# Performance work log

Measured on AMD Instinct MI355X. Metric: run time of the kernel, lower is better.

## Reference

```python
"""Hybrid bidirectional encoder layer (Hymba-style parallel head groups).

One layer computes x + RMSNorm_post( W_out [ hyena_group * silu(g_h) ; swa_group * silu(g_a) ] ).
Both head groups read RMSNorm_pre(x) through ONE combined input projection.
  hyena group : order-2 Hyena with a two-sided (bidirectional) implicit long filter, FFT convolution
  swa group   : windowed (+-128) grouped-query attention, ALiBi distance penalty, learned per-head sink
Inputs:  x (BATCH, SEQ, D_MODEL) float32, plus per-layer parameters stacked on a leading DEPTH axis.
Output:  (BATCH, SEQ, D_MODEL).
"""
import math
import jax, jax.numpy as jnp
from jax import lax
import numpy as np

D_MODEL = 1024
BATCH = 32
SEQ = 2048
DEPTH = 1

D_MIX = D_MODEL
D_HYENA = D_MIX // 2
D_ATTN = D_MIX - D_HYENA
N_HEADS = 8
HEAD_DIM = D_ATTN // N_HEADS
N_KV_HEADS = 2
Q_PER_KV = N_HEADS // N_KV_HEADS
KV_DIM = N_KV_HEADS * HEAD_DIM
WINDOW = 128
BLOCK = 128
SHORT_CONV = 3
FILTER_ORDER = 64
N_BANDS = 16
POS_EMB_DIM = 1 + 2 * N_BANDS
DECAY_TARGET = 1e-2
FAST_DECAY_PCT = 0.3
SLOW_DECAY_PCT = 1.5
RMS_EPS = 1e-6
NEG_INF = -1e30
D_IN = 3 * D_HYENA + D_HYENA + D_ATTN + 2 * KV_DIM + D_ATTN


def rmsnorm(x, g):
    xf = x.astype(jnp.float32)
    xf = xf * lax.rsqrt(jnp.mean(xf * xf, axis=-1, keepdims=True) + RMS_EPS)
    return (xf * g.astype(jnp.float32)).astype(x.dtype)


def short_conv(u, w, b):
    L = u.shape[1]
    half = SHORT_CONV // 2
    up = jnp.pad(u, ((0, 0), (half, SHORT_CONV - 1 - half), (0, 0)))
    y = up[:, 0:L] * w[0]
    for j in range(1, SHORT_CONV):
        y = y + up[:, j:j + L] * w[j]
    return y + b


def hyena_filter(L, w_f1, b_f1, w_f2, b_f2, w_f3, b_f3, w_f4, sin_freq):
    """Two-sided implicit filter laid out for a circular conv of length 2L: (2L, D_HYENA) float32."""
    f32 = jnp.float32
    t_np = np.arange(L, dtype=np.float32)
    t_norm_np = t_np / np.float32(max(L - 1, 1))
    w_np = np.float32(2.0 * math.pi) * t_np / np.float32(L)
    bands_np = np.linspace(1e-4, N_BANDS - 1, N_BANDS).astype(np.float32)
    ang_np = w_np[:, None] * bands_np[None, :]
    z = jnp.asarray(np.concatenate([t_norm_np[:, None], np.cos(ang_np), -np.sin(ang_np)], axis=-1))
    fr = sin_freq.astype(f32)
    h = jnp.sin(fr[0] * (z @ w_f1.astype(f32) + b_f1.astype(f32)))
    h = jnp.sin(fr[1] * (h @ w_f2.astype(f32) + b_f2.astype(f32)))
    h = jnp.sin(fr[2] * (h @ w_f3.astype(f32) + b_f3.astype(f32)))
    h = (h @ w_f4.astype(f32)).reshape(L, 2, D_HYENA)
    min_decay = math.log(DECAY_TARGET) / SLOW_DECAY_PCT
    max_decay = math.log(DECAY_TARGET) / FAST_DECAY_PCT
    deltas_np = np.abs(np.linspace(min_decay, max_decay, D_HYENA)).astype(np.float32)
    decay = jnp.asarray(np.exp(-t_norm_np[:, None] * deltas_np[None, :]).astype(np.float32))
    h = h * decay[:, None, :]
    h_fwd = h[:, 0, :]
    h_bwd = h[1:, 1, :]
    k = jnp.concatenate([h_fwd, jnp.zeros((1, D_HYENA), f32), h_bwd[::-1]], axis=0)
    return k * lax.rsqrt(jnp.sum(k * k, axis=0, keepdims=True) + 1e-12)


def hyena_mixer(u3, w_short, b_short, filt, hyena_d):
    L = u3.shape[1]
    uc = short_conv(u3, w_short, b_short)
    x0 = uc[..., :D_HYENA]
    x1 = uc[..., D_HYENA:2 * D_HYENA]
    v = uc[..., 2 * D_HYENA:]
    v = (v * x1).astype(jnp.float32)
    vf = jnp.fft.rfft(v, n=2 * L, axis=1)
    kf = jnp.fft.rfft(filt, axis=0)
    y = jnp.fft.irfft(vf * kf[None], n=2 * L, axis=1)[:, :L]
    y = (y + v * hyena_d.astype(jnp.float32)).astype(u3.dtype)
    return y * x0


def alibi_slopes_np():
    return np.exp2(-8.0 * np.arange(1, N_HEADS + 1, dtype=np.float32) / N_HEADS).astype(np.float32)


def windowed_attention(q, k, v, sink):
    B, L, _ = q.shape
    nb = L // BLOCK
    span = BLOCK + 2 * WINDOW
    scale = HEAD_DIM ** -0.5
    q5 = (q * scale).reshape(B, L, N_KV_HEADS, Q_PER_KV, HEAD_DIM)
    pad = ((0, 0), (WINDOW, WINDOW), (0, 0), (0, 0))
    k_pad = jnp.pad(k.reshape(B, L, N_KV_HEADS, HEAD_DIM), pad)
    v_pad = jnp.pad(v.reshape(B, L, N_KV_HEADS, HEAD_DIM), pad)
    slope = jnp.asarray(alibi_slopes_np().reshape(N_KV_HEADS, Q_PER_KV))
    sink_f = sink.astype(jnp.float32).reshape(N_KV_HEADS, Q_PER_KV)
    sk = sink_f[None, :, :, None]
    outs = []
    for i in range(nb):
        start = i * BLOCK
        qb = q5[:, start:start + BLOCK]
        kb = k_pad[:, start:start + span]
        vb = v_pad[:, start:start + span]
        q_pos = start + np.arange(BLOCK)
        k_pos = start - WINDOW + np.arange(span)
        rel_np = np.abs(k_pos[None, :] - q_pos[:, None])
        valid = jnp.asarray((rel_np <= WINDOW) & (k_pos >= 0)[None, :] & (k_pos < L)[None, :])
        rel = jnp.asarray(rel_np.astype(np.float32))
        s = jnp.einsum('bqkgd,bskd->bkgqs', qb, kb).astype(jnp.float32)
        s = s - slope[None, :, :, None, None] * rel
        s = jnp.where(valid, s, NEG_INF)
        m = jnp.maximum(jnp.max(s, axis=-1), sk)
        p = jnp.exp(s - m[..., None])
        den = jnp.sum(p, axis=-1) + jnp.exp(sk - m)
        o = jnp.einsum('bkgqs,bskd->bqkgd', p.astype(vb.dtype), vb)
        outs.append(o / jnp.transpose(den, (0, 3, 1, 2))[..., None].astype(o.dtype))
    out = jnp.concatenate(outs, axis=1)
    return out.reshape(B, L, D_ATTN)


def setup_inputs(seed: int = 0) -> dict:
    key = jax.random.key(seed)
    ks = jax.random.split(key, 20)
    nrm = jax.random.normal
    f32 = jnp.float32
    return {
        "x": nrm(ks[0], (BATCH, SEQ, D_MODEL), f32),
        "pre_g": 1.0 + 0.05 * nrm(ks[1], (DEPTH, D_MODEL), f32),
        "w_in": nrm(ks[2], (DEPTH, D_MODEL, D_IN), f32) * D_MODEL ** -0.5,
        "w_short": nrm(ks[3], (DEPTH, SHORT_CONV, 3 * D_HYENA), f32) * SHORT_CONV ** -0.5,
        "b_short": 0.02 * nrm(ks[4], (DEPTH, 3 * D_HYENA), f32),
        "w_f1": nrm(ks[5], (DEPTH, POS_EMB_DIM, FILTER_ORDER), f32) * POS_EMB_DIM ** -0.5,
        "b_f1": 0.1 * nrm(ks[6], (DEPTH, FILTER_ORDER), f32),
        "w_f2": nrm(ks[7], (DEPTH, FILTER_ORDER, FILTER_ORDER), f32) * FILTER_ORDER ** -0.5,
        "b_f2": 0.1 * nrm(ks[8], (DEPTH, FILTER_ORDER), f32),
        "w_f3": nrm(ks[9], (DEPTH, FILTER_ORDER, FILTER_ORDER), f32) * FILTER_ORDER ** -0.5,
        "b_f3": 0.1 * nrm(ks[10], (DEPTH, FILTER_ORDER), f32),
        "w_f4": nrm(ks[11], (DEPTH, FILTER_ORDER, 2 * D_HYENA), f32) * FILTER_ORDER ** -0.5,
        "sin_freq": 1.0 + 0.1 * nrm(ks[12], (DEPTH, 3, FILTER_ORDER), f32),
        "hyena_d": nrm(ks[13], (DEPTH, D_HYENA), f32),
        "attn_sink": 0.5 * nrm(ks[14], (DEPTH, N_HEADS), f32),
        "w_out": nrm(ks[15], (DEPTH, D_MIX, D_MODEL), f32) * D_MIX ** -0.5,
        "post_g": 1.0 + 0.05 * nrm(ks[16], (DEPTH, D_MODEL), f32),
    }


def reference(x, pre_g, w_in, w_short, b_short, w_f1, b_f1, w_f2, b_f2, w_f3, b_f3,
              w_f4, sin_freq, hyena_d, attn_sink, w_out, post_g):
    L = x.shape[1]
    o_hg = 3 * D_HYENA
    o_q = o_hg + D_HYENA
    o_k = o_q + D_ATTN
    o_v = o_k + KV_DIM
    o_ag = o_v + KV_DIM
    for l in range(DEPTH):
        h = rmsnorm(x, pre_g[l])
        z = h @ w_in[l]
        u_h, g_h = z[..., :o_hg], z[..., o_hg:o_q]
        q, k, v = z[..., o_q:o_k], z[..., o_k:o_v], z[..., o_v:o_ag]
        g_a = z[..., o_ag:]
        filt = hyena_filter(L, w_f1[l], b_f1[l], w_f2[l], b_f2[l], w_f3[l], b_f3[l],
                            w_f4[l], sin_freq[l])
        y_h = hyena_mixer(u_h, w_short[l], b_short[l], filt, hyena_d[l]) * jax.nn.silu(g_h)
        y_a = windowed_attention(q, k, v, attn_sink[l]) * jax.nn.silu(g_a)
        y = jnp.concatenate([y_h, y_a], axis=-1) @ w_out[l]
        x = x + rmsnorm(y, post_g[l])
    return x
```

## Files before the change

kernel.hip:

```cpp
#include <hip/hip_runtime.h>
#include <hip/hip_cooperative_groups.h>
#include <cstdio>
#include <cstdint>
namespace cg = cooperative_groups;

#define RPT_P0 1
#define RPT_P1 1
#define RPT_HY 1
#define RPT_AT 1
#define RPT_P3 1
#ifndef MK_N_LAUNCHES
#define MK_N_LAUNCHES 1
#endif

namespace pg8 {
#define PG8_LAS __attribute__((address_space(3)))
typedef unsigned short bf16_t;
typedef short bf16x8 __attribute__((ext_vector_type(8)));
typedef float f32x4 __attribute__((ext_vector_type(4)));
typedef unsigned u32x4 __attribute__((ext_vector_type(4)));
constexpr int BM = 256, BK = 64, HALF = 128, HTB = HALF * BK * 2  , STAGE_BYTES = 8 * HTB, NXCD = 8, WGM = 8;

__host__ __device__ __forceinline__ int lds_byte(int r, int c) { const int st = (r >> 4) * 2 + (c >> 5), rr = r & 15, cc = c & 31, ob = rr * 64 + cc * 2; return st * 1024 + (ob ^ (((ob >> 9) & 1) << 5)); }
__host__ __device__ __forceinline__ void stage_rc(int b, int& R, int& C) { const int st = b / 1024, sb = b % 1024, swz = sb ^ (((sb >> 9) & 1) << 5); R = (st >> 1) * 16 + swz / 64; C = (st & 1) * 32 + (swz % 64) / 2; }
__host__ __device__ __forceinline__ int perm32(int rho) { const int n = rho >> 4, i = rho & 15; return 8 * (i >> 2) + 4 * n + (i & 3); }

struct Unit { int pm, pn; };
struct Gemm { const bf16_t* A; const bf16_t* Bt; int M, N, K; };

struct StaticOrder {
    int nM, nN, nwg, G, c;
    __host__ __device__ void init(int M, int N, int G_, int c_) { nM = M / BM; nN = N / BM; nwg = nM * nN; G = G_; c = c_; }
    __host__ __device__ bool next(int i, Unit& u) const {
        const long L = (long)i * G + c; if (L >= nwg) return false;
        int wgid = (int)L; { const int q = nwg / NXCD, r = nwg % NXCD, xcd = wgid % NXCD, off = wgid / NXCD; wgid = (xcd < r ? xcd * (q + 1) : r * (q + 1) + (xcd - r) * q) + off; }
        const int nig = WGM * nN, gid = wgid / nig, fm = gid * WGM, gsz = (nM - fm) < WGM ? (nM - fm) : WGM;
        u.pm = fm + ((wgid % nig) % gsz); u.pn = (wgid % nig) / gsz; return true;
    }
    __device__ __forceinline__ void a_ready(const Unit&) const {}
    __device__ __forceinline__ void done(const Unit&) const {}
};
struct PanelOrder {
    int pm, ntn;
    __device__ bool next(int i, Unit& u) const { if (i >= ntn) return false; u.pm = pm; u.pn = i; return true; }
    __device__ __forceinline__ void a_ready(const Unit&) const {}
    __device__ __forceinline__ void done(const Unit&) const {}
};

typedef float f32x2 __attribute__((ext_vector_type(2))); typedef __bf16 bf16x2_t __attribute__((ext_vector_type(2)));
__device__ __forceinline__ unsigned cvt_pk_bf16(float lo, float hi) { f32x2 v = {lo, hi}; bf16x2_t b = __builtin_convertvector(v, bf16x2_t); return __builtin_bit_cast(unsigned, b); }
__device__ __forceinline__ float silu_f(float v) { return v * __builtin_amdgcn_rcpf(1.0f + __expf(-v)); }
__device__ __forceinline__ f32x4 silu4(f32x4 v) { return (f32x4){silu_f(v[0]), silu_f(v[1]), silu_f(v[2]), silu_f(v[3])}; }

struct EpiZT {
    static constexpr bool PERM = true, AFTER_DRAIN = false;
    bf16_t* O; int ldc;
    __device__ __forceinline__ void operator()(const f32x4 (&acc)[2][2][4][2], const Unit& u, int wr, int wc, int fr, int fq) const {
        const int row0 = u.pm * BM + wr * 64 + fr, col0 = u.pn * BM + wc * 32 + 8 * fq; const bool act = (u.pm >= 6);
#pragma unroll
        for (int ai = 0; ai < 2; ++ai)
#pragma unroll
            for (int m = 0; m < 4; ++m) { bf16_t* rowp = O + (size_t)(row0 + ai * HALF + m * 16) * ldc + col0;
#pragma unroll
                for (int bj = 0; bj < 2; ++bj) { f32x4 v0 = acc[ai][bj][m][0], v1 = acc[ai][bj][m][1];
                    if (act) { v0 = silu4(v0); v1 = silu4(v1); }
                    u32x4 w; w.x = cvt_pk_bf16(v0[0], v0[1]); w.y = cvt_pk_bf16(v0[2], v0[3]); w.z = cvt_pk_bf16(v1[0], v1[1]); w.w = cvt_pk_bf16(v1[2], v1[3]);
                    *(u32x4*)(rowp + bj * HALF) = w; } }
    }
};
struct EpiZA {
    static constexpr bool PERM = true, AFTER_DRAIN = false;
    bf16_t* O; int ldc; float qscale;
    __device__ __forceinline__ void operator()(const f32x4 (&acc)[2][2][4][2], const Unit& u, int wr, int wc, int fr, int fq) const {
        const int row0 = u.pm * BM + wr * 64 + fr, col0 = u.pn * BM + wc * 32 + 8 * fq; const bool act = (u.pn >= 3); const float sc = (u.pn < 2) ? qscale : 1.0f;
#pragma unroll
        for (int ai = 0; ai < 2; ++ai)
#pragma unroll
            for (int m = 0; m < 4; ++m) { bf16_t* rowp = O + (size_t)(row0 + ai * HALF + m * 16) * ldc + col0;
#pragma unroll
                for (int bj = 0; bj < 2; ++bj) { f32x4 v0 = acc[ai][bj][m][0], v1 = acc[ai][bj][m][1];
                    if (act) { v0 = silu4(v0); v1 = silu4(v1); }
                    v0 = v0 * sc; v1 = v1 * sc;
                    u32x4 w; w.x = cvt_pk_bf16(v0[0], v0[1]); w.y = cvt_pk_bf16(v0[2], v0[3]); w.z = cvt_pk_bf16(v1[0], v1[1]); w.w = cvt_pk_bf16(v1[2], v1[3]);
                    *(u32x4*)(rowp + bj * HALF) = w; } }
    }
};
struct EpiY {
    static constexpr bool PERM = true, AFTER_DRAIN = false;
    bf16_t* O; int ldc; float* SS;
    __device__ __forceinline__ void operator()(const f32x4 (&acc)[2][2][4][2], const Unit& u, int wr, int wc, int fr_in, int fq) const {
        int fr = fr_in; asm volatile("" : "+v"(fr));
        const int row0 = u.pm * BM + wr * 64 + fr, col0 = u.pn * BM + wc * 32 + 8 * fq;
#pragma unroll
// ... 250 lines not shown
    __syncthreads();
    {
        float a = 0.f;
#pragma unroll 3
        for (int k = 0; k < 33; ++k) a += zs[k] * F.w_f1()[k * 64 + lane];
        a += F.b_f1()[lane];
        zs[64 + lane] = sin_rev(F.sin_freq()[lane] * a);
    }
    __syncthreads();
    {
        float a = 0.f;
#pragma unroll 4
        for (int k = 0; k < 64; ++k) a += zs[64 + k] * F.w_f2()[k * 64 + lane];
        a += F.b_f2()[lane];
        zs[128 + lane] = sin_rev(F.sin_freq()[64 + lane] * a);
    }
    __syncthreads();
    {
        float a = 0.f;
#pragma unroll 4
        for (int k = 0; k < 64; ++k) a += zs[128 + k] * F.w_f3()[k * 64 + lane];
        a += F.b_f3()[lane];
        zs[192 + lane] = sin_rev(F.sin_freq()[128 + lane] * a);
    }
    __syncthreads();
    {
        float a[16];
#pragma unroll
        for (int j = 0; j < 16; ++j) a[j] = 0.f;
#pragma unroll 2
        for (int k = 0; k < 64; ++k) { const float hk = zs[192 + k]; const float* wr = F.w_f4() + (size_t)k * 1024 + lane;
#pragma unroll
            for (int j = 0; j < 16; ++j) a[j] += hk * wr[64 * j]; }
        const double min_decay = -4.605170185988091 / 1.5, max_decay = -4.605170185988091 / 0.3;
#pragma unroll
        for (int j = 0; j < 16; ++j) { const int col = lane + 64 * j, c = col & 511;
            double dl = min_decay + (double)c * ((max_decay - min_decay) / 511.0); if (c == 511) dl = max_decay;
            const float delta = (float)(dl < 0 ? -dl : dl);
            fo[col] = a[j] * expf(-(tn * delta)); }
    }
    __syncthreads();
    {
        const int tid = F.tid;
#pragma unroll
        for (int cc = 0; cc < 2; ++cc) { const int col = tid + 512 * cc; float v[8];
#pragma unroll
            for (int p = 0; p < 8; ++p) v[p] = *(const LAS float*)(F.lds + p * 16384 + 4096 + col * 4);
            f32x4* dst = (f32x4*)(F.FRAW() + (size_t)col * SEQ + 8 * item);
            dst[0] = (f32x4){v[0], v[1], v[2], v[3]}; dst[1] = (f32x4){v[4], v[5], v[6], v[7]}; }
    }
    __syncthreads();
}
__device__ __forceinline__ void p0_prologue(Frame& F) {
    LAS float* scr = (LAS float*)(F.lds + F.wave * 16384);
    const int gw = F.vcu * NWAVES + F.wave, NGW = F.G * NWAVES;
    constexpr int I1 = (DMODEL / 64) * (NIN / 32), I2 = (DMODEL / 64) * (DMODEL / 32);
    for (int it = gw; it < I1 + I2; it += NGW) {
        if (it < I1) p0_transpose_item(F.w_in(), DMODEL, NIN, F.W1T(), F.pre_g(), scr, it, F.lane);
        else p0_transpose_item(F.w_out(), DMODEL, DMODEL, F.W2T(), nullptr, scr, it - I1, F.lane);
    }
    for (int m4 = gw; m4 < MTOK / 4; m4 += NGW) rms_rows4_to_bf16(F.x() + (size_t)m4 * 4 * DMODEL, F.XN() + (size_t)m4 * 4 * DMODEL, F.lane);
    __syncthreads();
    for (int it = F.vcu; it < SEQ / 8; it += F.G) p0_filter_item(F, it);
}

constexpr int HY_CS = 8256;
constexpr int HY_TBL = 0, HY_VB = 8 * HY_CS;
constexpr int HY_VSTR = 2064;
constexpr int HY_SCW = 32 * 132 * 4;
static_assert(HY_VB + 32 * HY_VSTR <= LDS_BYTES && 8 * HY_SCW <= LDS_BYTES, "hyena LDS map");

__device__ __forceinline__ void conv8(float (&o)[8], const v4u c, float left, float right, float w0, float w1, float w2, float bias) {
    float e[10]; e[0] = left; e[9] = right;
    e[1] = bflo(c.x); e[2] = bfhi(c.x); e[3] = bflo(c.y); e[4] = bfhi(c.y); e[5] = bflo(c.z); e[6] = bfhi(c.z); e[7] = bflo(c.w); e[8] = bfhi(c.w);
#pragma unroll
    for (int j = 0; j < 8; ++j) o[j] = ((e[j] * w0 + e[j + 1] * w1) + e[j + 2] * w2) + bias;
}

__device__ __forceinline__ void hyena_unit(Frame& F, int c) {
    int tid = F.tid; asm volatile("" : "+v"(tid));
    const int lane = tid & 63, wave = F.wave, r = lane & 31, h = lane >> 5;
    LAS unsigned char* lds = F.lds;
    __syncthreads();
    {
        const float* ff = F.FRAW() + (size_t)c * SEQ; const float* fb = F.FRAW() + (size_t)(DHY + c) * SEQ;
        float rv[8]; float ssq = 0.f;
#pragma unroll
        for (int j = 0; j < 8; ++j) { const int n = tid + 512 * j; float v = 0.f;
            if (n <= 2047) v = ff[2047 - n]; else if (n <= 4094) v = fb[n - 2047];
            rv[j] = v; ssq += v * v; }
        ssq = wave_sum(ssq);
        LAS float* red = (LAS float*)(lds + HY_VB);
        if (lane == 0) red[wave] = ssq;
        __syncthreads();
        float tot = 0.f;
#pragma unroll
        for (int i = 0; i < 8; ++i) tot += red[i];
        const float scale = 1.0f / sqrtf(tot + 1e-12f);
#pragma unroll
        for (int j = 0; j < 8; ++j) { const int n = tid + 512 * j; const unsigned short bfv = (unsigned short)f2bf(rv[j] * scale);
#pragma unroll
            for (int q = 0; q < 8; ++q) { const int m = n - q; if (m >= 0) *(LAS unsigned short*)(lds + HY_TBL + q * HY_CS + 2 * m) = bfv; } }
    }
    const float wx0_0 = F.w_short()[c], wx0_1 = F.w_short()[1536 + c], wx0_2 = F.w_short()[3072 + c], bx0 = F.b_short()[c];
    const float wx1_0 = F.w_short()[DHY + c], wx1_1 = F.w_short()[1536 + DHY + c], wx1_2 = F.w_short()[3072 + DHY + c], bx1 = F.b_short()[DHY + c];
    const float wv_0 = F.w_short()[2 * DHY + c], wv_1 = F.w_short()[1536 + 2 * DHY + c], wv_2 = F.w_short()[3072 + 2 * DHY + c], bv = F.b_short()[2 * DHY + c];
    const float dskip = F.hyena_d()[c];
    const bf16* x0row = F.ZT() + (size_t)c * MTOK; const bf16* x1row = F.ZT() + (size_t)(DHY + c) * MTOK;
    const bf16* vrow = F.ZT() + (size_t)(2 * DHY + c) * MTOK; const bf16* grow = F.ZT() + (size_t)(3 * DHY + c) * MTOK;

    f32x16 acc[8];
#pragma unroll
    for (int i = 0; i < 8; ++i) acc[i] = f32x16{};
    bf16x8 fr[16];
    const int q = 7 - (r & 7);
    const int abase = HY_TBL + q * HY_CS + 4080 - 16 * (r >> 3) + 16 * h;
    const int bbase = HY_VB + r * HY_VSTR + 16 * h;
#define HY_LDA(a) (*(const LAS bf16x8*)(lds + abase - 32 * (a)))
#pragma unroll 1
    for (int ch = 0; ch < 2; ++ch) {
        __syncthreads();
#pragma unroll 1
        for (int itg = 0; itg < 2; ++itg) {
            v4u c1[4], cv[4]; unsigned hl1[4], hr1[4], hlv[4], hrv[4];
#pragma unroll
            for (int u = 0; u < 4; ++u) {
                const int idx = (itg * 4 + u) * 512 + tid, b = idx >> 7, sg = idx & 127, s = ch * 1024 + 8 * sg;
                const bf16* p1 = x1row + b * SEQ + s; const bf16* pv = vrow + b * SEQ + s;
                c1[u] = *(const v4u*)p1; cv[u] = *(const v4u*)pv;
                hl1[u] = p1[(s > 0) ? -1 : 0]; hr1[u] = p1[(s + 8 < SEQ) ? 8 : 7]; hlv[u] = pv[(s > 0) ? -1 : 0]; hrv[u] = pv[(s + 8 < SEQ) ? 8 : 7];
            }
#pragma unroll
            for (int u = 0; u < 4; ++u) {
                const int idx = (itg * 4 + u) * 512 + tid, b = idx >> 7, sg = idx & 127, s = ch * 1024 + 8 * sg;
                const float l1 = (s > 0) ? bf2f(hl1[u]) : 0.f, r1 = (s + 8 < SEQ) ? bf2f(hr1[u]) : 0.f;
                const float lv = (s > 0) ? bf2f(hlv[u]) : 0.f, rv_ = (s + 8 < SEQ) ? bf2f(hrv[u]) : 0.f;
                float o1[8], ov[8];
                conv8(o1, c1[u], l1, r1, wx1_0, wx1_1, wx1_2, bx1);
                conv8(ov, cv[u], lv, rv_, wv_0, wv_1, wv_2, bv);
                v4u w; w.x = pk2(ov[0] * o1[0], ov[1] * o1[1]); w.y = pk2(ov[2] * o1[2], ov[3] * o1[3]); w.z = pk2(ov[4] * o1[4], ov[5] * o1[5]); w.w = pk2(ov[6] * o1[6], ov[7] * o1[7]);
                *(LAS v4u*)(lds + HY_VB + b * HY_VSTR + sg * 16) = w;
            }
        }
        __syncthreads();
        {
#pragma unroll
            for (int s_ = 0; s_ < 15; ++s_) fr[s_] = HY_LDA(16 * wave - 64 * ch + s_);
            fr[15] = HY_LDA(16 * wave - 64 * ch - 1);
        }
#pragma unroll 1
        for (int body = 0; body < 4; ++body) {
            const int kl0 = body * 16, kg0 = ch * 64 + kl0;
#pragma unroll
            for (int kk = 0; kk < 16; ++kk) {
                const bf16x8 bfrag = *(const LAS bf16x8*)(lds + bbase + 32 * (kl0 + kk));
#pragma unroll
                for (int i = 0; i < 8; ++i) acc[i] = __builtin_amdgcn_mfma_f32_32x32x16_bf16(fr[(2 * i - kk) & 15], bfrag, acc[i], 0, 0, 0);
                fr[(14 - kk) & 15] = HY_LDA(16 * wave - 2 - (kg0 + kk));
            }
        }
    }
#undef HY_LDA
    __syncthreads();
    LAS float* sc = (LAS float*)(lds + wave * HY_SCW);
#pragma unroll
    for (int hh = 0; hh < 2; ++hh) {
#pragma unroll
        for (int ii = 0; ii < 4; ++ii)
#pragma unroll
            for (int rr = 0; rr < 16; ++rr) sc[r * 132 + 32 * ii + crow(rr, h)] = acc[4 * hh + ii][rr];
        LDS_WAIT(); asm volatile("" ::: "memory");
#pragma unroll 1
        for (int itg = 0; itg < 4; ++itg) {
            v4u c0[2], c1[2], cv[2], cgt[2]; unsigned hl0[2], hr0[2], hl1[2], hr1[2], hlv[2], hrv[2];
#pragma unroll
            for (int u = 0; u < 2; ++u) {
                const int b = 4 * (itg * 2 + u) + (lane >> 4), tg = lane & 15, t = 256 * wave + 128 * hh + 8 * tg;
                const size_t off = (size_t)b * SEQ + t;
                const bf16* p0 = x0row + off; const bf16* p1 = x1row + off; const bf16* pv = vrow + off;
                c0[u] = *(const v4u*)p0; c1[u] = *(const v4u*)p1; cv[u] = *(const v4u*)pv; cgt[u] = *(const v4u*)(grow + off);
                const int lo_ = (t > 0) ? -1 : 0, hi_ = (t + 8 < SEQ) ? 8 : 7;
                hl0[u] = p0[lo_]; hr0[u] = p0[hi_]; hl1[u] = p1[lo_]; hr1[u] = p1[hi_]; hlv[u] = pv[lo_]; hrv[u] = pv[hi_];
            }
#pragma unroll
            for (int u = 0; u < 2; ++u) {
                const int b = 4 * (itg * 2 + u) + (lane >> 4), tg = lane & 15, t = 256 * wave + 128 * hh + 8 * tg;
                const size_t off = (size_t)b * SEQ + t;
                const f32x4 y0 = *(const LAS f32x4*)(sc + b * 132 + 8 * tg), y1 = *(const LAS f32x4*)(sc + b * 132 + 8 * tg + 4);
                const bool hasl = t > 0, hasr = (t + 8 < SEQ);
                const float l0 = hasl ? bf2f(hl0[u]) : 0.f, r0 = hasr ? bf2f(hr0[u]) : 0.f;
                const float l1 = hasl ? bf2f(hl1[u]) : 0.f, r1 = hasr ? bf2f(hr1[u]) : 0.f;
                const float lv = hasl ? bf2f(hlv[u]) : 0.f, rv_ = hasr ? bf2f(hrv[u]) : 0.f;
                float o0[8], o1[8], ov[8];
                conv8(o0, c0[u], l0, r0, wx0_0, wx0_1, wx0_2, bx0);
                conv8(o1, c1[u], l1, r1, wx1_0, wx1_1, wx1_2, bx1);
                conv8(ov, cv[u], lv, rv_, wv_0, wv_1, wv_2, bv);
                const float yv[8] = {y0[0], y0[1], y0[2], y0[3], y1[0], y1[1], y1[2], y1[3]};
                const v4u cg_ = cgt[u];
                const float gt[8] = {bflo(cg_.x), bfhi(cg_.x), bflo(cg_.y), bfhi(cg_.y), bflo(cg_.z), bfhi(cg_.z), bflo(cg_.w), bfhi(cg_.w)};
                float res[8];
#pragma unroll
                for (int j = 0; j < 8; ++j) { const float vv = ov[j] * o1[j]; res[j] = ((yv[j] + vv * dskip) * o0[j]) * gt[j]; }
                v4u w; w.x = pk2(res[0], res[1]); w.y = pk2(res[2], res[3]); w.z = pk2(res[4], res[5]); w.w = pk2(res[6], res[7]);
                *(v4u*)(F.YT() + (size_t)c * MTOK + off) = w;
            }
        }
        LDS_WAIT(); asm volatile("" ::: "memory");
    }
}

constexpr int AT_QB = 128, AT_KSTR = 144, AT_VSTR = 192, AT_ROWS = AT_QB + 2 * WIN;
constexpr int AT_KS = 0, AT_VS = AT_ROWS * AT_KSTR  , AT_SCR = AT_VS + AT_ROWS * AT_VSTR  ;
constexpr int AT_UNITS = BATCH * 2 * (SEQ / AT_QB);
static_assert(AT_SCR + 8 * 128 <= LDS_BYTES, "attention LDS map");

__device__ __forceinline__ s16x4 lds_tr(const LAS unsigned char* p) {
    typedef short v4i16_t __attribute__((ext_vector_type(4)));
    return __builtin_bit_cast(s16x4, __builtin_amdgcn_ds_read_tr16_b64_v4i16((LAS v4i16_t*)p));
}

__device__ __forceinline__ void attn_unit(Frame& F, int uidx) {
    int tid = F.tid; asm volatile("" : "+v"(tid));
    const int lane = tid & 63, wave = F.wave, r = lane & 31, h = lane >> 5;
    LAS unsigned char* lds = F.lds;
    const int qb = uidx & 15, kvh = (uidx >> 4) & 1, b = uidx >> 5;
    const int q0 = qb * AT_QB, kbase = q0 - WIN; const size_t rowbase = (size_t)b * SEQ;
    __syncthreads();
    {
        v4u kk[6], vv[6];
#pragma unroll
        for (int u = 0; u < 6; ++u) { const int p = tid + u * NTHREADS, row = p >> 3, pc = p & 7, key = kbase + row;
            kk[u] = (v4u){0u, 0u, 0u, 0u}; vv[u] = (v4u){0u, 0u, 0u, 0u};
            if (key >= 0 && key < SEQ) { const bf16* src = F.ZA() + (rowbase + key) * NATC + 512 + 64 * kvh + 8 * pc; kk[u] = *(const v4u*)src; vv[u] = *(const v4u*)(src + 128); } }
#pragma unroll
        for (int u = 0; u < 6; ++u) { const int p = tid + u * NTHREADS, row = p >> 3, pc = p & 7;
            *(LAS v4u*)(lds + AT_KS + row * AT_KSTR + pc * 16) = kk[u];
            *(LAS v4u*)(lds + AT_VS + row * AT_VSTR + pc * 16) = vv[u]; }
    }
    __syncthreads();
    const int g = wave >> 1, hd = 4 * kvh + g;
    const float slope2 = exp2f(-(float)(hd + 1)) * LOG2E, sink2 = F.attn_sink()[hd] * LOG2E;
    float crel[16];
#pragma unroll
    for (int rr = 0; rr < 16; ++rr) { const int cr = crow(rr, h); crel[rr] = (float)(cr - r - WIN); }
    LAS float* wsf = (LAS float*)(lds + AT_SCR + wave * 128);
#pragma unroll 1
    for (int sb = 0; sb < 2; ++sb) {
        const int sub = 2 * (wave & 1) + sb, qs = q0 + 32 * sub;
        bf16x8 qf[4];
        { const bf16* qp = F.ZA() + (rowbase + qs + r) * NATC + 64 * hd + 8 * h;
#pragma unroll
          for (int d = 0; d < 4; ++d) qf[d] = *(const bf16x8*)(qp + 16 * d); }
        const int jlo = (4 - (qs >> 5)) > 0 ? (4 - (qs >> 5)) : 0, jhi = (((SEQ - qs) >> 5) + 3) < 8 ? (((SEQ - qs) >> 5) + 3) : 8;
        const LAS unsigned char* kp = lds + AT_KS + (32 * sub + r) * AT_KSTR + 16 * h;
        const LAS unsigned char* vp = lds + AT_VS + (32 * sub + 4 * h + ((lane & 15) >> 2)) * AT_VSTR + (16 * ((lane >> 4) & 1) + 4 * (lane & 3)) * 2;
#define AT_SCORES(S, j) do { S = f32x16{}; \
            _Pragma("unroll") for (int d = 0; d < 4; ++d) { const bf16x8 kf = *(const LAS bf16x8*)(kp + (j) * 32 * AT_KSTR + d * 32); S = __builtin_amdgcn_mfma_f32_32x32x16_bf16(kf, qf[d], S, 0, 0, 0); } \
            const float jo_ = (float)(32 * (j)); \
            _Pragma("unroll") for (int rr = 0; rr < 16; ++rr) S[rr] = S[rr] - slope2 * __builtin_fabsf(crel[rr] + jo_); \
            if ((j) == 0) { _Pragma("unroll") for (int rr = 0; rr < 16; ++rr) S[rr] = (crel[rr] >= -(float)WIN) ? S[rr] : -1e30f; } \
            if ((j) == 8) { _Pragma("unroll") for (int rr = 0; rr < 16; ++rr) S[rr] = (crel[rr] <= -(float)WIN) ? S[rr] : -1e30f; } } while (0)
        float mx = sink2;
#pragma unroll 1
        for (int j = jlo; j <= jhi; ++j) { f32x16 S; AT_SCORES(S, j);
#pragma unroll
            for (int rr = 0; rr < 16; ++rr) mx = fmaxf(mx, S[rr]); }
        mx = fmaxf(mx, __shfl_xor(mx, 32));
        float lsum = 0.f; f32x16 o0 = f32x16{}, o1 = f32x16{};
#pragma unroll 1
        for (int j = jlo; j <= jhi; ++j) { f32x16 S; AT_SCORES(S, j);
#pragma unroll
            for (int rr = 0; rr < 16; ++rr) { const float pexp = __builtin_amdgcn_exp2f(S[rr] - mx); S[rr] = pexp; lsum += pexp; }
#pragma unroll
            for (int ks = 0; ks < 2; ++ks) {
                v4u pw; pw.x = pk2(S[8 * ks + 0], S[8 * ks + 1]); pw.y = pk2(S[8 * ks + 2], S[8 * ks + 3]); pw.z = pk2(S[8 * ks + 4], S[8 * ks + 5]); pw.w = pk2(S[8 * ks + 6], S[8 * ks + 7]);
                const bf16x8 pf = __builtin_bit_cast(bf16x8, pw);
                const LAS unsigned char* vb = vp + (j * 32 + 16 * ks) * AT_VSTR;
                { const s16x4 lo = lds_tr(vb), hi4 = lds_tr(vb + 8 * AT_VSTR);
                  const bf16x8 vf = (bf16x8){lo[0], lo[1], lo[2], lo[3], hi4[0], hi4[1], hi4[2], hi4[3]};
                  o0 = __builtin_amdgcn_mfma_f32_32x32x16_bf16(pf, vf, o0, 0, 0, 0); }
                { const s16x4 lo = lds_tr(vb + 64), hi4 = lds_tr(vb + 64 + 8 * AT_VSTR);
                  const bf16x8 vf = (bf16x8){lo[0], lo[1], lo[2], lo[3], hi4[0], hi4[1], hi4[2], hi4[3]};
                  o1 = __builtin_amdgcn_mfma_f32_32x32x16_bf16(pf, vf, o1, 0, 0, 0); }
            }
        }
#undef AT_SCORES
        lsum += __shfl_xor(lsum, 32);
        lsum += __builtin_amdgcn_exp2f(sink2 - mx);
        if (h == 0) wsf[r] = 1.0f / lsum;
        LDS_WAIT(); asm volatile("" ::: "memory");
        float gt0[16], gt1[16];
#pragma unroll
        for (int rr = 0; rr < 16; ++rr) { const bf16* gp = F.ZA() + (rowbase + qs + crow(rr, h)) * NATC + 768 + 64 * hd + r; gt0[rr] = bf2f(gp[0]); gt1[rr] = bf2f(gp[32]); }
#pragma unroll
        for (int rr = 0; rr < 16; ++rr) {
            const int ql = crow(rr, h); const float inv = wsf[ql];
            bf16* op = F.YMIX() + (rowbase + qs + ql) * DMODEL + DHY + 64 * hd + r;
            op[0] = (bf16)f2bf(o0[rr] * inv * gt0[rr]);
            op[32] = (bf16)f2bf(o1[rr] * inv * gt1[rr]);
        }
        LDS_WAIT(); asm volatile("" ::: "memory");
    }
}

__device__ __forceinline__ void p3_panel(Frame& F, int pm) {
    int tid = F.tid, lane = F.lane; const int wave = F.wave;
    asm volatile("" : "+v"(tid), "+v"(lane));
#ifndef P3_NO_A
    {
        const int ml = tid & 255, half = tid >> 8;
        const size_t m = (size_t)pm * 256 + ml;
#pragma unroll 4
        for (int oc = half * 32; oc < half * 32 + 32; ++oc) {
            const bf16* src = F.YT() + (size_t)(8 * oc) * MTOK + m;
            unsigned e[8];
#pragma unroll
            for (int i = 0; i < 8; ++i) e[i] = src[(size_t)i * MTOK];
            v4u w; w.x = e[0] | (e[1] << 16); w.y = e[2] | (e[3] << 16); w.z = e[4] | (e[5] << 16); w.w = e[6] | (e[7] << 16);
            *(v4u*)(F.YMIX() + m * DMODEL + 8 * oc) = w;
        }
    }
#endif
    VM_WAIT(); __syncthreads();
    {
        const bf16* w2 = F.W2T(); const bf16* ym = F.YMIX();
        asm volatile("" : "+s"(w2), "+s"(ym));
        pg8::Gemm g{ym, w2, MTOK, DMODEL, DMODEL}; pg8::PanelOrder S{pm, DMODEL / 256};
        pg8::EpiY E{F.YRAW(), DMODEL, F.SS()};
        pg8::gemm_phase<pg8::EpiY, pg8::PanelOrder, true, true>(F.lds, g, S, E);
    }
    VM_WAIT(); __syncthreads();
    asm volatile("" : "+v"(lane));
#ifndef P3_NO_C
    {
        f32x4 gq[4];
#pragma unroll
        for (int j = 0; j < 4; ++j) gq[j] = *((const f32x4*)F.post_g() + lane + 64 * j);
#pragma unroll 1
        for (int i = 0; i < 32; i += 4) {
            const size_t row0 = (size_t)pm * 256 + wave * 32 + i;
            float ss[4]; v2u yw[4][4]; f32x4 xv[4][4];
#pragma unroll
            for (int q = 0; q < 4; ++q) { const size_t row = row0 + q;
                ss[q] = (lane < 16) ? F.SS()[row * 16 + lane] : 0.f;
                const v2u* yr = (const v2u*)(F.YRAW() + row * DMODEL) + lane; const f32x4* xr = (const f32x4*)(F.x() + row * DMODEL) + lane;
#pragma unroll
                for (int j = 0; j < 4; ++j) { yw[q][j] = yr[64 * j]; xv[q][j] = xr[64 * j]; } }
#pragma unroll
            for (int o = 1; o < 16; o <<= 1) {
#pragma unroll
                for (int q = 0; q < 4; ++q) ss[q] += __shfl_xor(ss[q], o); }
#pragma unroll
            for (int q = 0; q < 4; ++q) { const float tot = __shfl(ss[q], 0); const float rstd = 1.0f / sqrtf(tot * (1.0f / DMODEL) + RMS_EPS);
                f32x4* orow = (f32x4*)(F.out() + (row0 + q) * DMODEL) + lane;
#pragma unroll
                for (int j = 0; j < 4; ++j) { const v2u y = yw[q][j]; const f32x4 x = xv[q][j];
                    f32x4 o; o.x = x.x + bflo(y.x) * rstd * gq[j].x; o.y = x.y + bfhi(y.x) * rstd * gq[j].y; o.z = x.z + bflo(y.y) * rstd * gq[j].z; o.w = x.w + bfhi(y.y) * rstd * gq[j].w;
                    orow[64 * j] = o; } }
        }
    }
#endif
    __syncthreads();
}

__global__ void __launch_bounds__(NTHREADS, 2) hybrid_fwd(Args args) {
    extern __shared__ __attribute__((aligned(16))) unsigned char lds_raw[];
    Frame F;
    F.lds = (LAS unsigned char*)lds_raw;
    F.tid = threadIdx.x; F.lane = F.tid & 63; F.wave = __builtin_amdgcn_readfirstlane(F.tid >> 6);
    F.G = gridDim.x; { const int bx = blockIdx.x; F.vcu = (F.G % 8 == 0) ? (bx % 8) * (F.G / 8) + bx / 8 : bx; }
    F.A = &args;
    const int lo = args.ph_lo, hi = args.ph_hi;
#define IN(k) (lo <= (k) && (k) < hi)
#define SEAM(k) do { if (IN(k) && IN((k) + 1)) { cg::this_grid().sync(); } } while (0)

#ifndef NO_P0
    if (IN(0)) { for (int rp_ = 0; rp_ < RPT_P0; ++rp_) p0_prologue(F); }
#endif
    SEAM(0);
#ifndef NO_P1
    if (IN(1)) for (int rp_ = 0; rp_ < RPT_P1; ++rp_) {
        { pg8::Gemm g{F.W1T(), F.XN(), NHYC, MTOK, DMODEL}; pg8::StaticOrder S; S.init(NHYC, MTOK, F.G, (int)blockIdx.x);
          pg8::EpiZT E{F.ZT(), MTOK};
          pg8::gemm_phase<pg8::EpiZT, pg8::StaticOrder, true, true>(F.lds, g, S, E); }
        { pg8::Gemm g{F.XN(), F.W1T() + (size_t)NHYC * DMODEL, MTOK, NATC, DMODEL}; pg8::StaticOrder S; S.init(MTOK, NATC, F.G, (int)blockIdx.x);
          pg8::EpiZA E{F.ZA(), NATC, QSCALE};
          pg8::gemm_phase<pg8::EpiZA, pg8::StaticOrder, true, true>(F.lds, g, S, E); }
    }
#endif
    SEAM(1);
    if (IN(2)) {
#ifndef NO_HY
        for (int rp_ = 0; rp_ < RPT_HY; ++rp_) for (int c = F.vcu; c < DHY; c += F.G) hyena_unit(F, c);
#endif
        const int nau = AT_UNITS, per = (nau + F.G - 1) / F.G;
#ifndef NO_AT
        for (int rp_ = 0; rp_ < RPT_AT; ++rp_) for (int i = 0; i < per; ++i) { const int u = F.vcu * per + i; if (u < nau) attn_unit(F, u); }
#endif
    }
    SEAM(2);
    if (IN(3)) {
#ifndef NO_P3
        for (int rp_ = 0; rp_ < RPT_P3; ++rp_) for (int pm = F.vcu; pm < MTOK / 256; pm += F.G) p3_panel(F, pm);
#endif
    }
#undef IN
#undef SEAM
}

extern "C" void kernel_launch(void* const* d_in, const int* in_sizes, int n_in, void* d_out, int out_size, void* d_ws, size_t ws_size, hipStream_t stream) {
    static int grid = 0;
    if (grid == 0) {
        if (n_in != 17 || in_sizes[0] != MTOK * DMODEL || out_size != MTOK * DMODEL || ws_size < WS_END) {
            fprintf(stderr, "kernel_launch: unexpected shapes (n_in %d, in0 %d, out %d, ws %zu); nothing launched\n", n_in, n_in > 0 ? in_sizes[0] : -1, out_size, ws_size); grid = -1; return; }
        int dev = 0, cus = 0, per_cu = 0;
        if (hipGetDevice(&dev) != hipSuccess || hipDeviceGetAttribute(&cus, hipDeviceAttributeMultiprocessorCount, dev) != hipSuccess) { fprintf(stderr, "kernel_launch: device query failed\n"); grid = -1; return; }
        if (hipFuncSetAttribute((const void*)hybrid_fwd, hipFuncAttributeMaxDynamicSharedMemorySize, LDS_BYTES) != hipSuccess) { fprintf(stderr, "kernel_launch: hipFuncSetAttribute failed\n"); grid = -1; return; }
        if (hipOccupancyMaxActiveBlocksPerMultiprocessor(&per_cu, (const void*)hybrid_fwd, NTHREADS, LDS_BYTES) != hipSuccess || per_cu < 1) {
            fprintf(stderr, "kernel_launch: occupancy query reports %d workgroups per CU; nothing launched\n", per_cu); (void)hipGetLastError(); grid = -1; return; }
        grid = cus;
    }
    if (grid < 0) return;
    Args a{};
    for (int i = 0; i < 17; ++i) a.in[i] = (const float*)d_in[i];
    a.out = (float*)d_out; a.ws = (unsigned char*)d_ws;
#if MK_N_LAUNCHES == 1
    a.ph_lo = 0; a.ph_hi = 4;
    void* kargs[] = {&a};
    const hipError_t e = hipLaunchCooperativeKernel((const void*)hybrid_fwd, dim3(grid), dim3(NTHREADS), kargs, LDS_BYTES, stream);
    if (e != hipSuccess) fprintf(stderr, "kernel_launch: cooperative launch failed: %s (grid %d)\n", hipGetErrorString(e), grid);
#else
    for (int p = 0; p < 4; ++p) {
        a.ph_lo = p; a.ph_hi = p + 1;
        hipLaunchKernelGGL(hybrid_fwd, dim3(grid), dim3(NTHREADS), LDS_BYTES, stream, a);
        const hipError_t le = hipPeekAtLastError();
        if (le != hipSuccess) { fprintf(stderr, "kernel_launch: launch %d failed: %s\n", p, hipGetErrorName(le)); break; }
    }
#endif
}
```

Measured before the change: 1.329 ms.

## Replace grid sync with hierarchical XCD barrier and restage attention output

Replaces the cooperative-groups grid sync between phases with a custom two-level barrier built on global atomics: blocks first count within their XCD, then one leader per XCD meets the others, and a memset clears the control words before each launch. The attention unit now preloads Q fragments for both sub-blocks and the gate vectors up front, swizzles the V layout in LDS with a narrower stride, and stages the output in LDS so the gated result is written with 16-byte vector stores instead of scattered scalar stores. Repeat-count macros are added for profiling but default to one. The intent is to cut barrier latency and make the attention epilogue stores coalesced, at the cost of an extra memset per launch and a spin barrier that has a timeout fallback.

```diff
diff --git a/kernel.hip b/kernel.hip
--- a/kernel.hip
+++ b/kernel.hip
@@ -9,6 +9,13 @@
 #define RPT_HY 1
 #define RPT_AT 1
 #define RPT_P3 1
+#define RPT_HY_TBL 1
+#define RPT_HY_STG 1
+#define RPT_HY_EPI 1
+#define RPT_P3_A 1
+#define RPT_P3_C 1
+#define MK_XCD_BARRIER 1
+#define MK_COOP 1
 #ifndef MK_N_LAUNCHES
 #define MK_N_LAUNCHES 1
 #endif
@@ -425,7 +432,7 @@
     const int lane = tid & 63, wave = F.wave, r = lane & 31, h = lane >> 5;
     LAS unsigned char* lds = F.lds;
     __syncthreads();
-    {
+    for (int rp_ = 0; rp_ < RPT_HY_TBL; ++rp_) { if (rp_) __syncthreads();
         const float* ff = F.FRAW() + (size_t)c * SEQ; const float* fb = F.FRAW() + (size_t)(DHY + c) * SEQ;
         float rv[8]; float ssq = 0.f;
 #pragma unroll
@@ -464,18 +471,18 @@
     for (int ch = 0; ch < 2; ++ch) {
         __syncthreads();
 #pragma unroll 1
-        for (int itg = 0; itg < 2; ++itg) {
+        for (int itg = 0; itg < 2 * RPT_HY_STG; ++itg) {
             v4u c1[4], cv[4]; unsigned hl1[4], hr1[4], hlv[4], hrv[4];
 #pragma unroll
             for (int u = 0; u < 4; ++u) {
-                const int idx = (itg * 4 + u) * 512 + tid, b = idx >> 7, sg = idx & 127, s = ch * 1024 + 8 * sg;
+                const int idx = ((itg & 1) * 4 + u) * 512 + tid, b = idx >> 7, sg = idx & 127, s = ch * 1024 + 8 * sg;
                 const bf16* p1 = x1row + b * SEQ + s; const bf16* pv = vrow + b * SEQ + s;
                 c1[u] = *(const v4u*)p1; cv[u] = *(const v4u*)pv;
                 hl1[u] = p1[(s > 0) ? -1 : 0]; hr1[u] = p1[(s + 8 < SEQ) ? 8 : 7]; hlv[u] = pv[(s > 0) ? -1 : 0]; hrv[u] = pv[(s + 8 < SEQ) ? 8 : 7];
             }
 #pragma unroll
             for (int u = 0; u < 4; ++u) {
-                const int idx = (itg * 4 + u) * 512 + tid, b = idx >> 7, sg = idx & 127, s = ch * 1024 + 8 * sg;
+                const int idx = ((itg & 1) * 4 + u) * 512 + tid, b = idx >> 7, sg = idx & 127, s = ch * 1024 + 8 * sg;
                 const float l1 = (s > 0) ? bf2f(hl1[u]) : 0.f, r1 = (s + 8 < SEQ) ? bf2f(hr1[u]) : 0.f;
                 const float lv = (s > 0) ? bf2f(hlv[u]) : 0.f, rv_ = (s + 8 < SEQ) ? bf2f(hrv[u]) : 0.f;
                 float o1[8], ov[8];
@@ -514,11 +521,11 @@
             for (int rr = 0; rr < 16; ++rr) sc[r * 132 + 32 * ii + crow(rr, h)] = acc[4 * hh + ii][rr];
         LDS_WAIT(); asm volatile("" ::: "memory");
 #pragma unroll 1
-        for (int itg = 0; itg < 4; ++itg) {
+        for (int itg = 0; itg < 4 * RPT_HY_EPI; ++itg) {
             v4u c0[2], c1[2], cv[2], cgt[2]; unsigned hl0[2], hr0[2], hl1[2], hr1[2], hlv[2], hrv[2];
 #pragma unroll
             for (int u = 0; u < 2; ++u) {
-                const int b = 4 * (itg * 2 + u) + (lane >> 4), tg = lane & 15, t = 256 * wave + 128 * hh + 8 * tg;
+                const int b = 4 * ((itg & 3) * 2 + u) + (lane >> 4), tg = lane & 15, t = 256 * wave + 128 * hh + 8 * tg;
                 const size_t off = (size_t)b * SEQ + t;
                 const bf16* p0 = x0row + off; const bf16* p1 = x1row + off; const bf16* pv = vrow + off;
                 c0[u] = *(const v4u*)p0; c1[u] = *(const v4u*)p1; cv[u] = *(const v4u*)pv; cgt[u] = *(const v4u*)(grow + off);
@@ -527,7 +534,7 @@
             }
 #pragma unroll
             for (int u = 0; u < 2; ++u) {
-                const int b = 4 * (itg * 2 + u) + (lane >> 4), tg = lane & 15, t = 256 * wave + 128 * hh + 8 * tg;
+                const int b = 4 * ((itg & 3) * 2 + u) + (lane >> 4), tg = lane & 15, t = 256 * wave + 128 * hh + 8 * tg;
                 const size_t off = (size_t)b * SEQ + t;
                 const f32x4 y0 = *(const LAS f32x4*)(sc + b * 132 + 8 * tg), y1 = *(const LAS f32x4*)(sc + b * 132 + 8 * tg + 4);
                 const bool hasl = t > 0, hasr = (t + 8 < SEQ);
@@ -552,10 +559,10 @@
     }
 }
 
-constexpr int AT_QB = 128, AT_KSTR = 144, AT_VSTR = 192, AT_ROWS = AT_QB + 2 * WIN;
-constexpr int AT_KS = 0, AT_VS = AT_ROWS * AT_KSTR  , AT_SCR = AT_VS + AT_ROWS * AT_VSTR  ;
+constexpr int AT_QB = 128, AT_KSTR = 144, AT_VSTR = 128, AT_ROWS = AT_QB + 2 * WIN;
+constexpr int AT_KS = 0, AT_VS = AT_ROWS * AT_KSTR  , AT_SCR = AT_VS + AT_ROWS * AT_VSTR  , AT_OST = AT_SCR + 8 * 128  ;
 constexpr int AT_UNITS = BATCH * 2 * (SEQ / AT_QB);
-static_assert(AT_SCR + 8 * 128 <= LDS_BYTES, "attention LDS map");
+static_assert(AT_OST + 8 * 4096 <= LDS_BYTES - 64, "attention LDS map");
 
 __device__ __forceinline__ s16x4 lds_tr(const LAS unsigned char* p) {
     typedef short v4i16_t __attribute__((ext_vector_type(4)));
@@ -568,6 +575,11 @@
     LAS unsigned char* lds = F.lds;
     const int qb = uidx & 15, kvh = (uidx >> 4) & 1, b = uidx >> 5;
     const int q0 = qb * AT_QB, kbase = q0 - WIN; const size_t rowbase = (size_t)b * SEQ;
+    const int g = wave >> 1, hd = 4 * kvh + g;
+    bf16x8 qfa[4], qfb[4];
+    { const bf16* qp = F.ZA() + (rowbase + q0 + 64 * (wave & 1) + r) * NATC + 64 * hd + 8 * h;
+#pragma unroll
+      for (int d = 0; d < 4; ++d) { qfa[d] = *(const bf16x8*)(qp + 16 * d); qfb[d] = *(const bf16x8*)(qp + (size_t)32 * NATC + 16 * d); } }
     __syncthreads();
     {
         v4u kk[6], vv[6];
@@ -578,25 +590,29 @@
 #pragma unroll
         for (int u = 0; u < 6; ++u) { const int p = tid + u * NTHREADS, row = p >> 3, pc = p & 7;
             *(LAS v4u*)(lds + AT_KS + row * AT_KSTR + pc * 16) = kk[u];
-            *(LAS v4u*)(lds + AT_VS + row * AT_VSTR + pc * 16) = vv[u]; }
-    }
-    __syncthreads();
-    const int g = wave >> 1, hd = 4 * kvh + g;
+            *(LAS v4u*)(lds + AT_VS + row * AT_VSTR + (((pc >> 2) ^ ((row >> 1) & 1)) * 64) + (pc & 3) * 16) = vv[u]; }
+    }
+    __syncthreads();
     const float slope2 = exp2f(-(float)(hd + 1)) * LOG2E, sink2 = F.attn_sink()[hd] * LOG2E;
     float crel[16];
 #pragma unroll
     for (int rr = 0; rr < 16; ++rr) { const int cr = crow(rr, h); crel[rr] = (float)(cr - r - WIN); }
     LAS float* wsf = (LAS float*)(lds + AT_SCR + wave * 128);
-#pragma unroll 1
+    LAS unsigned short* stg = (LAS unsigned short*)(lds + AT_OST + wave * 4096);
+    const int vsw = (lane >> 3) & 1;
+#pragma unroll
     for (int sb = 0; sb < 2; ++sb) {
         const int sub = 2 * (wave & 1) + sb, qs = q0 + 32 * sub;
         bf16x8 qf[4];
-        { const bf16* qp = F.ZA() + (rowbase + qs + r) * NATC + 64 * hd + 8 * h;
-#pragma unroll
-          for (int d = 0; d < 4; ++d) qf[d] = *(const bf16x8*)(qp + 16 * d); }
+#pragma unroll
+        for (int d = 0; d < 4; ++d) qf[d] = sb ? qfb[d] : qfa[d];
         const int jlo = (4 - (qs >> 5)) > 0 ? (4 - (qs >> 5)) : 0, jhi = (((SEQ - qs) >> 5) + 3) < 8 ? (((SEQ - qs) >> 5) + 3) : 8;
         const LAS unsigned char* kp = lds + AT_KS + (32 * sub + r) * AT_KSTR + 16 * h;
-        const LAS unsigned char* vp = lds + AT_VS + (32 * sub + 4 * h + ((lane & 15) >> 2)) * AT_VSTR + (16 * ((lane >> 4) & 1) + 4 * (lane & 3)) * 2;
+        const LAS unsigned char* vp0 = lds + AT_VS + (32 * sub + 4 * h + ((lane & 15) >> 2)) * AT_VSTR + (16 * ((lane >> 4) & 1) + 4 * (lane & 3)) * 2 + vsw * 64;
+        const LAS unsigned char* vp1 = lds + AT_VS + (32 * sub + 4 * h + ((lane & 15) >> 2)) * AT_VSTR + (16 * ((lane >> 4) & 1) + 4 * (lane & 3)) * 2 + (vsw ^ 1) * 64;
+        v4u gt4[4];
+#pragma unroll
+        for (int i = 0; i < 4; ++i) gt4[i] = *(const v4u*)(F.ZA() + (rowbase + qs + i * 8 + (lane >> 3)) * NATC + 768 + 64 * hd + 8 * (lane & 7));
 #define AT_SCORES(S, j) do { S = f32x16{}; \
             _Pragma("unroll") for (int d = 0; d < 4; ++d) { const bf16x8 kf = *(const LAS bf16x8*)(kp + (j) * 32 * AT_KSTR + d * 32); S = __builtin_amdgcn_mfma_f32_32x32x16_bf16(kf, qf[d], S, 0, 0, 0); } \
             const float jo_ = (float)(32 * (j)); \
@@ -618,11 +634,11 @@
             for (int ks = 0; ks < 2; ++ks) {
                 v4u pw; pw.x = pk2(S[8 * ks + 0], S[8 * ks + 1]); pw.y = pk2(S[8 * ks + 2], S[8 * ks + 3]); pw.z = pk2(S[8 * ks + 4], S[8 * ks + 5]); pw.w = pk2(S[8 * ks + 6], S[8 * ks + 7]);
                 const bf16x8 pf = __builtin_bit_cast(bf16x8, pw);
-                const LAS unsigned char* vb = vp + (j * 32 + 16 * ks) * AT_VSTR;
-                { const s16x4 lo = lds_tr(vb), hi4 = lds_tr(vb + 8 * AT_VSTR);
+                const int vo = (j * 32 + 16 * ks) * AT_VSTR;
+                { const s16x4 lo = lds_tr(vp0 + vo), hi4 = lds_tr(vp0 + vo + 8 * AT_VSTR);
                   const bf16x8 vf = (bf16x8){lo[0], lo[1], lo[2], lo[3], hi4[0], hi4[1], hi4[2], hi4[3]};
                   o0 = __builtin_amdgcn_mfma_f32_32x32x16_bf16(pf, vf, o0, 0, 0, 0); }
-                { const s16x4 lo = lds_tr(vb + 64), hi4 = lds_tr(vb + 64 + 8 * AT_VSTR);
+                { const s16x4 lo = lds_tr(vp1 + vo), hi4 = lds_tr(vp1 + vo + 8 * AT_VSTR);
                   const bf16x8 vf = (bf16x8){lo[0], lo[1], lo[2], lo[3], hi4[0], hi4[1], hi4[2], hi4[3]};
                   o1 = __builtin_amdgcn_mfma_f32_32x32x16_bf16(pf, vf, o1, 0, 0, 0); }
             }
@@ -632,16 +648,16 @@
         lsum += __builtin_amdgcn_exp2f(sink2 - mx);
         if (h == 0) wsf[r] = 1.0f / lsum;
         LDS_WAIT(); asm volatile("" ::: "memory");
-        float gt0[16], gt1[16];
-#pragma unroll
-        for (int rr = 0; rr < 16; ++rr) { const bf16* gp = F.ZA() + (rowbase + qs + crow(rr, h)) * NATC + 768 + 64 * hd + r; gt0[rr] = bf2f(gp[0]); gt1[rr] = bf2f(gp[32]); }
-#pragma unroll
-        for (int rr = 0; rr < 16; ++rr) {
-            const int ql = crow(rr, h); const float inv = wsf[ql];
-            bf16* op = F.YMIX() + (rowbase + qs + ql) * DMODEL + DHY + 64 * hd + r;
-            op[0] = (bf16)f2bf(o0[rr] * inv * gt0[rr]);
-            op[32] = (bf16)f2bf(o1[rr] * inv * gt1[rr]);
-        }
+#pragma unroll
+        for (int rr = 0; rr < 16; ++rr) { const int ql = crow(rr, h); const float inv = wsf[ql];
+            stg[ql * 64 + r] = (unsigned short)f2bf(o0[rr] * inv); stg[ql * 64 + 32 + r] = (unsigned short)f2bf(o1[rr] * inv); }
+        LDS_WAIT(); asm volatile("" ::: "memory");
+#pragma unroll
+        for (int i = 0; i < 4; ++i) { const int row = i * 8 + (lane >> 3), ch = lane & 7;
+            const v4u ov = *(const LAS v4u*)(stg + row * 64 + ch * 8); const v4u gv = gt4[i];
+            v4u w; w.x = pk2(bflo(ov.x) * bflo(gv.x), bfhi(ov.x) * bfhi(gv.x)); w.y = pk2(bflo(ov.y) * bflo(gv.y), bfhi(ov.y) * bfhi(gv.y));
+            w.z = pk2(bflo(ov.z) * bflo(gv.z), bfhi(ov.z) * bfhi(gv.z)); w.w = pk2(bflo(ov.w) * bflo(gv.w), bfhi(ov.w) * bfhi(gv.w));
+            *(v4u*)(F.YMIX() + (rowbase + qs + row) * DMODEL + DHY + 64 * hd + 8 * ch) = w; }
         LDS_WAIT(); asm volatile("" ::: "memory");
     }
 }
@@ -650,7 +666,7 @@
     int tid = F.tid, lane = F.lane; const int wave = F.wave;
     asm volatile("" : "+v"(tid), "+v"(lane));
 #ifndef P3_NO_A
-    {
+    for (int rp_ = 0; rp_ < RPT_P3_A; ++rp_) {
         const int ml = tid & 255, half = tid >> 8;
         const size_t m = (size_t)pm * 256 + ml;
 #pragma unroll 4
@@ -675,7 +691,7 @@
     VM_WAIT(); __syncthreads();
     asm volatile("" : "+v"(lane));
 #ifndef P3_NO_C
-    {
+    for (int rp_ = 0; rp_ < RPT_P3_C; ++rp_) {
         f32x4 gq[4];
 #pragma unroll
         for (int j = 0; j < 4; ++j) gq[j] = *((const f32x4*)F.post_g() + lane + 64 * j);
@@ -703,6 +719,77 @@
         }
     }
 #endif
+    __syncthreads();
+}
+
+typedef __attribute__((address_space(1))) unsigned gu32;
+constexpr size_t WS_CTL = 0, CTL_ZERO_BYTES = 65536;
+constexpr int MISC_OFF = LDS_BYTES - 64;
+#define XB_TMO      128
+#define XB_XCNT(j)  (256  + 64 * (j))
+#define XB_XSUB(j)  (1280 + 64 * (j))
+#define XB_XGEN(j)  (2304 + 64 * (j))
+#define XB_TOP      3328
+#define XB_TOPGEN   3392
+#define XCD_BAR_WORDS 3456
+#define XB_SPIN_CAP (1u << 18)
+
+__device__ __forceinline__ unsigned xb_ld(unsigned* p)              { return __hip_atomic_load(p, __ATOMIC_RELAXED, __HIP_MEMORY_SCOPE_AGENT); }
+__device__ __forceinline__ unsigned xb_add(unsigned* p, unsigned v) { return __hip_atomic_fetch_add(p, v, __ATOMIC_RELAXED, __HIP_MEMORY_SCOPE_AGENT); }
+__device__ __forceinline__ unsigned xb_xcc_id() { return (unsigned)__builtin_amdgcn_s_getreg((3 << 11) | 20) & 0xFu; }
+#define XB_SPIN(cond, bar) do { unsigned _sp = 0; while (cond) { __builtin_amdgcn_s_sleep(1); \
+    if ((++_sp & 255u) == 0u) { if (xb_ld(&(bar)[XB_TMO])) break; if (_sp > XB_SPIN_CAP) { atomicAdd(&(bar)[XB_TMO], 1u); break; } } } } while (0)
+
+struct XcdBarrier {
+    unsigned* bar; unsigned x;
+    volatile LAS unsigned* st;
+};
+
+__device__ __forceinline__ XcdBarrier xcd_barrier_post(unsigned* bar, volatile LAS unsigned* st) {
+    XcdBarrier b; b.bar = bar; b.x = xb_xcc_id(); b.st = st;
+    if (threadIdx.x == 0) (void)xb_add(&bar[XB_XCNT(b.x)], 1u);
+    return b;
+}
+__device__ __forceinline__ void xcd_barrier_complete(unsigned* bar, unsigned x, unsigned& nloc, unsigned& nx) {
+    const unsigned G = gridDim.x * gridDim.y * gridDim.z;
+    unsigned sum, cnt, mine, sp = 0u;
+    for (;;) {
+        sum = 0u; cnt = 0u; mine = 0u;
+#pragma unroll
+        for (unsigned j = 0; j < 16; ++j) { const unsigned c = xb_ld(&bar[XB_XCNT(j)]); sum += c; cnt += (c > 0u) ? 1u : 0u; mine = (j == x) ? c : mine; }
+        if (sum == G) break;
+        __builtin_amdgcn_s_sleep(1);
+        if ((++sp & 255u) == 0u) { if (xb_ld(&bar[XB_TMO])) break; if (sp > XB_SPIN_CAP) { atomicAdd(&bar[XB_TMO], 1u); break; } }
+    }
+    nloc = mine > 0u ? mine : 1u; nx = cnt > 0u ? cnt : 1u;
+}
+
+__device__ __forceinline__ void xcd_barrier(const XcdBarrier& b) {
+    asm volatile("s_waitcnt vmcnt(0)" ::: "memory");
+    __syncthreads();
+    if (threadIdx.x == 0) {
+        unsigned* bar = b.bar;
+        __builtin_amdgcn_s_waitcnt(0);
+        unsigned nloc = b.st[0], nx = b.st[1];
+        if (nloc == 0u) { xcd_barrier_complete(bar, b.x, nloc, nx); b.st[0] = nloc; b.st[1] = nx; }
+        const unsigned old = xb_add(&bar[XB_XSUB(b.x)], 1u);
+        const unsigned gen = old / nloc;
+        if (old + 1u == (gen + 1u) * nloc) {
+            __builtin_amdgcn_fence(__ATOMIC_RELEASE, "agent");
+            asm volatile("s_waitcnt vmcnt(0)" ::: "memory");
+            const unsigned og = xb_add(&bar[XB_TOP], 1u);
+            const unsigned tg = og / nx;
+            if (og + 1u == (tg + 1u) * nx) xb_add(&bar[XB_TOPGEN], 1u);
+            else XB_SPIN(xb_ld(&bar[XB_TOPGEN]) == tg, bar);
+            __builtin_amdgcn_fence(__ATOMIC_ACQUIRE, "agent");
+            xb_add(&bar[XB_XGEN(b.x)], 1u);
+            asm volatile("s_waitcnt vmcnt(0)" ::: "memory");
+        } else {
+            XB_SPIN(xb_ld(&bar[XB_XGEN(b.x)]) == gen, bar);
+            __builtin_amdgcn_fence(__ATOMIC_ACQUIRE, "agent");
+            asm volatile("s_waitcnt vmcnt(0)" ::: "memory");
+        }
+    }
     __syncthreads();
 }
 
@@ -714,8 +801,17 @@
     F.G = gridDim.x; { const int bx = blockIdx.x; F.vcu = (F.G % 8 == 0) ? (bx % 8) * (F.G / 8) + bx / 8 : bx; }
     F.A = &args;
     const int lo = args.ph_lo, hi = args.ph_hi;
+#if MK_XCD_BARRIER
+    if (F.tid < 16) ((volatile LAS unsigned*)(F.lds + MISC_OFF))[F.tid] = 0u;
+    __syncthreads();
+    XcdBarrier bar = xcd_barrier_post((unsigned*)(args.ws + WS_CTL), (volatile LAS unsigned*)(F.lds + MISC_OFF));
+#endif
 #define IN(k) (lo <= (k) && (k) < hi)
+#if MK_XCD_BARRIER
+#define SEAM(k) do { if (IN(k) && IN((k) + 1)) { xcd_barrier(bar); } } while (0)
+#else
 #define SEAM(k) do { if (IN(k) && IN((k) + 1)) { cg::this_grid().sync(); } } while (0)
+#endif
 
 #ifndef NO_P0
     if (IN(0)) { for (int rp_ = 0; rp_ < RPT_P0; ++rp_) p0_prologue(F); }
@@ -769,9 +865,16 @@
     a.out = (float*)d_out; a.ws = (unsigned char*)d_ws;
 #if MK_N_LAUNCHES == 1
     a.ph_lo = 0; a.ph_hi = 4;
+#if MK_XCD_BARRIER
+    if (hipMemsetAsync((char*)d_ws + WS_CTL, 0, CTL_ZERO_BYTES, stream) != hipSuccess) { fprintf(stderr, "kernel_launch: hipMemsetAsync failed\n"); return; }
+#endif
+#if MK_COOP
     void* kargs[] = {&a};
     const hipError_t e = hipLaunchCooperativeKernel((const void*)hybrid_fwd, dim3(grid), dim3(NTHREADS), kargs, LDS_BYTES, stream);
     if (e != hipSuccess) fprintf(stderr, "kernel_launch: cooperative launch failed: %s (grid %d)\n", hipGetErrorString(e), grid);
+#else
+    hipLaunchKernelGGL(hybrid_fwd, dim3(grid), dim3(NTHREADS), LDS_BYTES, stream, a);
+#endif
 #else
     for (int p = 0; p < 4; ++p) {
         a.ph_lo = p; a.ph_hi = p + 1;
```

New measurement: 1.176 ms. -11.5%, faster.
